# Kernel optimization log

Measured on AMD Instinct MI355X. Metric: run time of the kernel, lower is better.

Reference implementation:

```python
import functools
import jax, jax.numpy as jnp
from jax import lax
import numpy as np

D_MODEL = 2048
BATCH = 4
SEQ = 4096
DEPTH = 1
DEC_BATCH = 128
DEC_SEQ = 4
PAST_LEN = 16384

D_RNN = D_MODEL // 2
RNN_BLOCKS = 8
RNN_BLOCK = D_RNN // RNN_BLOCKS
CONV_W = 4
LRU_C = 8.0
HEAD_DIM = 64
N_Q_HEADS = D_MODEL // 2 // HEAD_DIM
N_KV_HEADS = 4
GROUP = N_Q_HEADS // N_KV_HEADS
WINDOW = 128
ROT_DIM = HEAD_DIM // 4
ROPE_THETA = 500000.0
N_KEYS = 128
N_EXPERTS = N_KEYS * N_KEYS
PEER_HEADS = 8
PEER_TOPK = 16
D_KEY = 256
PEER_CHUNK = 128
D_PLE = 256
EPS = 1e-6
NEG_INF = -1e30
IN_SIZES = [D_RNN, D_RNN, N_Q_HEADS * HEAD_DIM, N_KV_HEADS * HEAD_DIM, N_KV_HEADS * HEAD_DIM, D_MODEL, D_MODEL]
D_IN = sum(IN_SIZES)


def rmsnorm(x, g):
    xf = x.astype(jnp.float32)
    y = xf * lax.rsqrt(jnp.mean(xf * xf, axis=-1, keepdims=True) + EPS) * g.astype(jnp.float32)
    return y.astype(x.dtype)


def rope_partial(x, pos):
    half = ROT_DIM // 2
    inv = ROPE_THETA ** (-jnp.arange(0, ROT_DIM, 2, dtype=jnp.float32) / ROT_DIM)
    ang = pos.astype(jnp.float32)[:, None] * inv[None, :]
    cos = jnp.cos(ang)[:, None, :]
    sin = jnp.sin(ang)[:, None, :]
    xf = x.astype(jnp.float32)
    x1, x2 = xf[..., :half], xf[..., half:ROT_DIM]
    y = jnp.concatenate([x1 * cos - x2 * sin, x2 * cos + x1 * sin, xf[..., ROT_DIM:]], axis=-1)
    return y.astype(x.dtype)


def causal_conv(x, buf, w, b):
    T = x.shape[1]
    xp = jnp.concatenate([buf.astype(x.dtype), x], axis=1)
    y = b + sum(w[k] * xp[:, k:k + T] for k in range(CONV_W))
    return y, xp[:, xp.shape[1] - (CONV_W - 1):]


def linear_recurrence(a, b, h0):
    b = b.at[:, 0].add(a[:, 0] * h0)

    def combine(c1, c2):
        a1, b1 = c1
        a2, b2 = c2
        return a1 * a2, a2 * b1 + b2

    _, h = lax.associative_scan(combine, (a, b), axis=1)
    return h


def rglru(x, h0, pos, w_r, b_r, w_i, b_i, lam):
    B, T, _ = x.shape
    xb = x.reshape(B, T, RNN_BLOCKS, RNN_BLOCK)
    r = jax.nn.sigmoid((jnp.einsum('btnc,ncd->btnd', xb, w_r).reshape(B, T, D_RNN) + b_r).astype(jnp.float32))
    i = jax.nn.sigmoid((jnp.einsum('btnc,ncd->btnd', xb, w_i).reshape(B, T, D_RNN) + b_i).astype(jnp.float32))
    log_a = -LRU_C * r * jax.nn.softplus(-lam.astype(jnp.float32))
    a = jnp.exp(log_a)
    mult = jnp.where(pos[None, :, None] == 0, 1.0, jnp.sqrt(-jnp.expm1(2.0 * log_a)))
    h = linear_recurrence(a, mult * i * x.astype(jnp.float32), h0.astype(jnp.float32))
    return h.astype(x.dtype), h[:, -1]


def sink_attention(q, k, v, mask, sinks):
    s = jnp.einsum('bnqkgd,bnskd->bnkgqs', q.astype(jnp.float32), k.astype(jnp.float32)) * (HEAD_DIM ** -0.5)
    s = jnp.where(mask[None, :, None, None], s, NEG_INF)
    sk = sinks.astype(jnp.float32).reshape(N_KV_HEADS, GROUP)[None, None, :, :, None, None]
    m = jnp.maximum(jnp.max(s, axis=-1, keepdims=True), sk)
    p = jnp.exp(s - m)
    denom = jnp.sum(p, axis=-1, keepdims=True) + jnp.exp(sk - m)
    return jnp.einsum('bnkgqs,bnskd->bnqkgd', p / denom, v.astype(jnp.float32))


def swa_prompt(q, k, v, sinks):
    B, S = q.shape[:2]
    nb = S // WINDOW
    qb = q.reshape(B, nb, WINDOW, N_KV_HEADS, GROUP, HEAD_DIM)
    kb = k.reshape(B, nb, WINDOW, N_KV_HEADS, HEAD_DIM)
    vb = v.reshape(B, nb, WINDOW, N_KV_HEADS, HEAD_DIM)
    kk = jnp.concatenate([jnp.concatenate([jnp.zeros_like(kb[:, :1]), kb[:, :-1]], axis=1), kb], axis=2)
    vv = jnp.concatenate([jnp.concatenate([jnp.zeros_like(vb[:, :1]), vb[:, :-1]], axis=1), vb], axis=2)
    i = jnp.arange(WINDOW)[:, None]
    j = jnp.arange(2 * WINDOW)[None, :]
    d = WINDOW + i - j
    valid = (d >= 0) & (d < WINDOW)
    mask = jnp.where(jnp.arange(nb)[:, None, None] == 0, valid & (j >= WINDOW), valid)
    o = sink_attention(qb, kk, vv, mask, sinks).reshape(B, S, N_Q_HEADS * HEAD_DIM)
    keep = min(WINDOW, S)
    return o, k[:, S - keep:], v[:, S - keep:]


def swa_sample(q, k, v, sinks, cache_k, cache_v, past_len):
    B, T = q.shape[:2]
    w_buf = cache_k.shape[1]
    kk = jnp.concatenate([cache_k.astype(k.dtype), k], axis=1)
    vv = jnp.concatenate([cache_v.astype(v.dtype), v], axis=1)
    qpos = past_len + jnp.arange(T)
    kpos = past_len - w_buf + jnp.arange(w_buf + T)
    d = qpos[:, None] - kpos[None, :]
    mask = (d >= 0) & (d < WINDOW)
    o = sink_attention(q.reshape(B, 1, T, N_KV_HEADS, GROUP, HEAD_DIM), kk[:, None], vv[:, None], mask[None], sinks)
    o = o.reshape(B, T, N_Q_HEADS * HEAD_DIM)
    return o, kk[:, kk.shape[1] - w_buf:], vv[:, vv.shape[1] - w_buf:]


def peer(x, w_q, sub_keys, u, v):
    B, T, D = x.shape
    n = B * T
    xt = x.reshape(n, D)
    q = (xt @ w_q).reshape(n, PEER_HEADS, 2, D_KEY // 2)
    s = jnp.einsum('nhpd,hpkd->nhpk', q.astype(jnp.float32), sub_keys.astype(jnp.float32))
    s1, i1 = lax.top_k(s[:, :, 0], PEER_TOPK)
    s2, i2 = lax.top_k(s[:, :, 1], PEER_TOPK)
    cand = (s1[..., :, None] + s2[..., None, :]).reshape(n, PEER_HEADS, PEER_TOPK * PEER_TOPK)
    cidx = (i1[..., :, None] * N_KEYS + i2[..., None, :]).reshape(n, PEER_HEADS, PEER_TOPK * PEER_TOPK)
    top_s, sel = lax.top_k(cand, PEER_TOPK)
    idx = jnp.take_along_axis(cidx, sel, axis=-1)
    g = jax.nn.softmax(top_s, axis=-1)
    n_pad = -(-n // PEER_CHUNK) * PEER_CHUNK
    pad = n_pad - n
    nc = n_pad // PEER_CHUNK
    xc = jnp.pad(xt, ((0, pad), (0, 0))).reshape(nc, PEER_CHUNK, D)
    ic = jnp.pad(idx, ((0, pad), (0, 0), (0, 0))).reshape(nc, PEER_CHUNK, PEER_HEADS, PEER_TOPK)
    gc = jnp.pad(g, ((0, pad), (0, 0), (0, 0))).reshape(nc, PEER_CHUNK, PEER_HEADS, PEER_TOPK)

    def chunk(args):
        xb, ib, gb = args
        hb = jax.nn.gelu(jnp.einsum('chkd,cd->chk', u[ib], xb).astype(jnp.float32))
        return jnp.einsum('chk,chkd->cd', (hb * gb).astype(v.dtype), v[ib])

    out = lax.map(chunk, (xc, ic, gc))
    return out.reshape(n_pad, D)[:n].reshape(B, T, D).astype(x.dtype)


def decoder_layer(x, ple, pos, conv_buf, h0, attn_fn, norm_mix, w_in, conv_w, conv_b, w_rgate, b_rgate,
                  w_igate, b_igate, lru_lambda, w_proj_rnn, q_norm, k_norm, attn_sinks, w_proj_attn, w_out,
                  norm_ffn, w_peer_q, peer_sub_keys, peer_u, peer_v, w_ple, norm_ple, w_ple_gate):
    B, T, _ = x.shape
    n1 = rmsnorm(x, norm_mix)
    z = n1 @ w_in
    offs = np.cumsum(IN_SIZES)[:-1].tolist()
    xr, gr, q, k, v, ga, gb = jnp.split(z, offs, axis=-1)
    xr, conv_new = causal_conv(xr, conv_buf, conv_w, conv_b)
    hr, h_last = rglru(xr, h0, pos, w_rgate, b_rgate, w_igate, b_igate, lru_lambda)
    branch_a = (hr * jax.nn.gelu(gr)) @ w_proj_rnn
    q = rope_partial(rmsnorm(q.reshape(B, T, N_Q_HEADS, HEAD_DIM), q_norm), pos)
    k = rope_partial(rmsnorm(k.reshape(B, T, N_KV_HEADS, HEAD_DIM), k_norm), pos)
    v = v.reshape(B, T, N_KV_HEADS, HEAD_DIM)
    o, k_buf, v_buf = attn_fn(q, k, v, attn_sinks)
    branch_b = o.astype(x.dtype) @ w_proj_attn
    merged = jax.nn.sigmoid(ga) * branch_a + jax.nn.sigmoid(gb) * branch_b
    x = x + merged @ w_out
    x = x + peer(rmsnorm(x, norm_ffn), w_peer_q, peer_sub_keys, peer_u, peer_v)
    x = x + (ple @ w_ple) * jax.nn.sigmoid(rmsnorm(x, norm_ple) @ w_ple_gate)
    return x, conv_new, h_last, k_buf, v_buf


def setup_inputs(seed: int = 0) -> dict:
    key = jax.random.key(seed)
    ks = jax.random.split(key, 40)
    f32 = jnp.float32
    nrm = lambda k, shape, scale: jax.random.normal(k, shape, f32) * scale
    w_buf = min(WINDOW, PAST_LEN)
    a0 = jax.random.uniform(ks[20], (DEPTH, D_RNN), f32, 0.9, 0.999)
    return {
        "x_prompt": nrm(ks[0], (BATCH, SEQ, D_MODEL), 1.0),
        "x_sample": nrm(ks[1], (DEC_BATCH, DEC_SEQ, D_MODEL), 1.0),
        "p_prompt": nrm(ks[2], (DEPTH, BATCH, SEQ, D_PLE), 1.0),
        "p_sample": nrm(ks[3], (DEPTH, DEC_BATCH, DEC_SEQ, D_PLE), 1.0),
        "state_conv": nrm(ks[4], (DEPTH, DEC_BATCH, CONV_W - 1, D_RNN), 1.0),
        "state_rglru": nrm(ks[5], (DEPTH, DEC_BATCH, D_RNN), 0.5),
        "cache_k": nrm(ks[6], (DEPTH, DEC_BATCH, w_buf, N_KV_HEADS, HEAD_DIM), 1.0),
        "cache_v": nrm(ks[7], (DEPTH, DEC_BATCH, w_buf, N_KV_HEADS, HEAD_DIM), 1.0),
        "norm_mix": 1.0 + nrm(ks[8], (DEPTH, D_MODEL), 0.01),
        "w_in": nrm(ks[9], (DEPTH, D_MODEL, D_IN), D_MODEL ** -0.5),
        "conv_w": nrm(ks[10], (DEPTH, CONV_W, D_RNN), CONV_W ** -0.5),
        "conv_b": nrm(ks[11], (DEPTH, D_RNN), 0.01),
        "w_rgate": nrm(ks[12], (DEPTH, RNN_BLOCKS, RNN_BLOCK, RNN_BLOCK), RNN_BLOCK ** -0.5),
        "b_rgate": nrm(ks[13], (DEPTH, D_RNN), 0.01),
        "w_igate": nrm(ks[14], (DEPTH, RNN_BLOCKS, RNN_BLOCK, RNN_BLOCK), RNN_BLOCK ** -0.5),
        "b_igate": nrm(ks[15], (DEPTH, D_RNN), 0.01),
        "lru_lambda": jnp.log(a0) - jnp.log1p(-a0),
        "w_proj_rnn": nrm(ks[16], (DEPTH, D_RNN, D_MODEL), D_RNN ** -0.5),
        "q_norm": 1.0 + nrm(ks[17], (DEPTH, HEAD_DIM), 0.01),
        "k_norm": 1.0 + nrm(ks[18], (DEPTH, HEAD_DIM), 0.01),
        "attn_sinks": nrm(ks[19], (DEPTH, N_Q_HEADS), 0.5),
        "w_proj_attn": nrm(ks[21], (DEPTH, N_Q_HEADS * HEAD_DIM, D_MODEL), (N_Q_HEADS * HEAD_DIM) ** -0.5),
        "w_out": nrm(ks[22], (DEPTH, D_MODEL, D_MODEL), D_MODEL ** -0.5),
        "norm_ffn": 1.0 + nrm(ks[23], (DEPTH, D_MODEL), 0.01),
        "w_peer_q": nrm(ks[24], (DEPTH, D_MODEL, PEER_HEADS * D_KEY), D_MODEL ** -0.5),
        "peer_sub_keys": nrm(ks[25], (DEPTH, PEER_HEADS, 2, N_KEYS, D_KEY // 2), (D_KEY // 2) ** -0.5),
        "peer_u": nrm(ks[26], (DEPTH, N_EXPERTS, D_MODEL), D_MODEL ** -0.5),
        "peer_v": nrm(ks[27], (DEPTH, N_EXPERTS, D_MODEL), (PEER_HEADS * PEER_TOPK) ** -0.5),
        "w_ple": nrm(ks[28], (DEPTH, D_PLE, D_MODEL), D_PLE ** -0.5),
        "norm_ple": 1.0 + nrm(ks[29], (DEPTH, D_MODEL), 0.01),
        "w_ple_gate": nrm(ks[30], (DEPTH, D_MODEL, D_MODEL), D_MODEL ** -0.5),
    }

# ... rest of the reference not shown
```

## Files before the change

kernel.hip:

```cpp
#include <hip/hip_runtime.h>
#include <hip/hip_cooperative_groups.h>
#include <stdint.h>
#include <cstdio>
namespace cg = cooperative_groups;

#ifndef MEGA
#define MEGA 1
#endif

typedef unsigned short bf16_t;
using bf16x8 = __attribute__((ext_vector_type(8))) short;
using f32x16 = __attribute__((ext_vector_type(16))) float;
using u32x8 = __attribute__((ext_vector_type(8))) unsigned;
using u32x2 = __attribute__((ext_vector_type(2))) unsigned;

#define NTOK 16896
#define NPROMPT 16384
#define EPSF 1e-6f

#define OFF_R1   ((size_t)0)
#define OFF_ZR   (OFF_R1 + (size_t)69206016)
#define OFF_ZG   (OFF_ZR + (size_t)121110528)
#define OFF_W    (OFF_ZG + (size_t)138412032)
#define OFF_U    (OFF_W + (size_t)67108864)
// ... 110 lines not shown
  }
#define GL_STAGE(s, ko)                                                                                             \
  _Pragma("unroll") for (int i_ = 0; i_ < 4; i_++) {                                                                \
    __builtin_amdgcn_global_load_lds((const unsigned*)(A + aoff[i_] + (ko)),                                        \
                                     (unsigned*)(smem + (s) * 32768 + t * 16 + i_ * 4096), 16, 0, 0);               \
    __builtin_amdgcn_global_load_lds((const unsigned*)(B + boff[i_] + (ko)),                                        \
                                     (unsigned*)(smem + (s) * 32768 + 16384 + t * 16 + i_ * 4096), 16, 0, 0);       \
  }
  const int lane_off = ((fr * 64 + fq * 16) ^ ((fr >> 3) << 5));
  const int a_base = wm * 8192 + lane_off, b_base = 16384 + wn * 8192 + lane_off;
  __syncthreads();
  GL_STAGE(0, 0)
  const int nt = K >> 6;
  for (int kt = 0; kt < nt; kt++) {
    const int cur = kt & 1;
    __syncthreads();
    if (kt + 1 < nt) { GL_STAGE(cur ^ 1, (kt + 1) * 64) }
    const char* sb = smem + cur * 32768;
#pragma unroll
    for (int k2 = 0; k2 < 2; k2++) {
      bf16x8 af[4], bfr[4];
#pragma unroll
      for (int m = 0; m < 4; m++) af[m] = *(const bf16x8*)(sb + a_base + m * 2048 + k2 * 1024);
#pragma unroll
      for (int n = 0; n < 4; n++) bfr[n] = *(const bf16x8*)(sb + b_base + n * 2048 + k2 * 1024);
#pragma unroll
      for (int n = 0; n < 4; n++)
#pragma unroll
        for (int m = 0; m < 4; m++) acc[n][m] = __builtin_amdgcn_mfma_f32_16x16x32_bf16(bfr[n], af[m], acc[n][m], 0, 0, 0);
    }
  }
}
__device__ __forceinline__ void zero_acc4(f32x4 (&acc)[4][4]) {
#pragma unroll
  for (int i = 0; i < 4; i++)
#pragma unroll
    for (int j = 0; j < 4; j++) acc[i][j] = (f32x4){0.f, 0.f, 0.f, 0.f};
}
#define LROW2 (wm * 64 + (lane & 15))
#define LCOL2 (wn * 64 + (lane >> 4) * 4)

#define G3_STAGE_BYTES 40960
#define G3_B_OFF 24576
__device__ __forceinline__ void gemm_loop3(f32x4 (&acc)[4][6], const bf16_t* __restrict__ A, int lda,
                                           const bf16_t* __restrict__ B, int ldb, int K, char* smem) {
  const int t = threadIdx.x, lane = t & 63, w = t >> 6, wm = w >> 1, wn = w & 1;
  const int fr = lane & 15, fq = lane >> 4;
  unsigned aoff[6], boff[4];
#pragma unroll
  for (int i = 0; i < 6; i++) {
    int R, C;
    stage_rc(t * 16 + i * 4096, R, C);
    aoff[i] = R * lda + C;
    if (i < 4) { const int rho = R & 31, Rp = (R & ~31) + 8 * ((rho & 15) >> 2) + 4 * (rho >> 4) + (rho & 3); boff[i] = Rp * ldb + C; }
  }
#define G3_ISSUE(s, ko)                                                                                        \
  {                                                                                                            \
    char* sb_ = smem + (s) * G3_STAGE_BYTES + t * 16;                                                          \
    _Pragma("unroll") for (int i_ = 0; i_ < 6; i_++)                                                           \
        __builtin_amdgcn_global_load_lds((const unsigned*)(A + (unsigned)(aoff[i_] + (ko))), (unsigned*)(sb_ + i_ * 4096), 16, 0, 0); \
    _Pragma("unroll") for (int i_ = 0; i_ < 4; i_++)                                                           \
        __builtin_amdgcn_global_load_lds((const unsigned*)(B + (unsigned)(boff[i_] + (ko))), (unsigned*)(sb_ + G3_B_OFF + i_ * 4096), 16, 0, 0); \
  }
  const int lane_off = ((fr * 64 + fq * 16) ^ ((fr >> 3) << 5));
  const int a_base = wm * 12288 + lane_off, b_base = G3_B_OFF + wn * 8192 + lane_off;
  __syncthreads();
  const int nt = K >> 6;
  G3_ISSUE(0, 0)
  for (int kt = 0; kt < nt; kt++) {
    const int cur = kt & 1;
    __syncthreads();
    if (kt + 1 < nt) G3_ISSUE(cur ^ 1, (kt + 1) * 64)
    const char* sb = smem + cur * G3_STAGE_BYTES;
#pragma unroll
    for (int k2 = 0; k2 < 2; k2++) {
      bf16x8 af[6], bfr[4];
#pragma unroll
      for (int m = 0; m < 6; m++) af[m] = *(const bf16x8*)(sb + a_base + m * 2048 + k2 * 1024);
#pragma unroll
      for (int n = 0; n < 4; n++) bfr[n] = *(const bf16x8*)(sb + b_base + n * 2048 + k2 * 1024);
#pragma unroll
      for (int n = 0; n < 4; n++)
#pragma unroll
        for (int m = 0; m < 6; m++) acc[n][m] = __builtin_amdgcn_mfma_f32_16x16x32_bf16(bfr[n], af[m], acc[n][m], 0, 0, 0);
      __builtin_amdgcn_sched_barrier(0);
    }
  }
}
__device__ __forceinline__ void zero_acc6(f32x4 (&acc)[4][6]) {
#pragma unroll
  for (int i = 0; i < 4; i++)
#pragma unroll
    for (int j = 0; j < 6; j++) acc[i][j] = (f32x4){0.f, 0.f, 0.f, 0.f};
}
#define LROW3 (wm * 96 + (lane & 15))
#define LCOL8 (wn * 64 + (lane >> 4) * 8)

__device__ __forceinline__ void lds_gemm128(f32x16 (&acc)[2][2], const bf16_t (*A2)[136], const bf16_t (*B2)[136]) {
  const int t = threadIdx.x, lane = t & 63, w = t >> 6, wm = w >> 1, wn = w & 1;
  const int fr = lane & 31, fk = (lane >> 5) * 8;
#pragma unroll
  for (int kk = 0; kk < 8; kk++) {
    bf16x8 a0 = *(const bf16x8*)&A2[wm * 64 + fr][kk * 16 + fk];
    bf16x8 a1 = *(const bf16x8*)&A2[wm * 64 + 32 + fr][kk * 16 + fk];
    bf16x8 b0 = *(const bf16x8*)&B2[wn * 64 + fr][kk * 16 + fk];
    bf16x8 b1 = *(const bf16x8*)&B2[wn * 64 + 32 + fr][kk * 16 + fk];
    acc[0][0] = __builtin_amdgcn_mfma_f32_32x32x16_bf16(a0, b0, acc[0][0], 0, 0, 0);
    acc[0][1] = __builtin_amdgcn_mfma_f32_32x32x16_bf16(a0, b1, acc[0][1], 0, 0, 0);
    acc[1][0] = __builtin_amdgcn_mfma_f32_32x32x16_bf16(a1, b0, acc[1][0], 0, 0, 0);
    acc[1][1] = __builtin_amdgcn_mfma_f32_32x32x16_bf16(a1, b1, acc[1][1], 0, 0, 0);
  }
}
__device__ __forceinline__ void load_b2(bf16_t (*B2)[136], const bf16_t* __restrict__ src) {
  const int t = threadIdx.x;
#pragma unroll
  for (int i = 0; i < 8; i++) {
    int c = t + 256 * i, row = c >> 4, col = (c & 15) * 8;
    *(uint4*)&B2[row][col] = *(const uint4*)(src + row * 128 + col);
  }
}
__device__ __forceinline__ void zero_acc(f32x16 (&acc)[2][2]) {
#pragma unroll
  for (int i = 0; i < 2; i++)
#pragma unroll
    for (int j = 0; j < 2; j++)
#pragma unroll
      for (int r = 0; r < 16; r++) acc[i][j][r] = 0.f;
}
#define ACC_ROW(i, r) (wm * 64 + (i) * 32 + ((r) & 3) + 8 * ((r) >> 2) + 4 * (lane >> 5))
#define ACC_COL(j) (wn * 64 + (j) * 32 + (lane & 31))
#define EPI_VARS const int lane = threadIdx.x & 63, wm = threadIdx.x >> 7, wn = (threadIdx.x >> 6) & 1;
#define ROWC(i, r) ((i) * 32 + ((r) & 3) + 8 * ((r) >> 2))
#define LROW (wm * 64 + 4 * (lane >> 5))
#define LCOL (wn * 64 + (lane & 31))
__device__ __forceinline__ unsigned opaque_u(unsigned v) { asm volatile("" : "+v"(v)); return v; }

typedef float nt_f4 __attribute__((ext_vector_type(4)));
__device__ __forceinline__ float4 ld_nt4(const float* p) { nt_f4 v = __builtin_nontemporal_load((const nt_f4*)p); return make_float4(v.x, v.y, v.z, v.w); }
__device__ void transpose_tile(const float* __restrict__ src, int ld_src, bf16_t* __restrict__ dst, int ld_dst,
                               int k0, int n0, const float* __restrict__ kscale, char* smem) {
  float (*tile)[65] = (float (*)[65])smem;
  const int t = threadIdx.x;
  __syncthreads();
  const int n4 = (t & 15) * 4, kr = t >> 4;
#pragma unroll
  for (int i = 0; i < 4; i++) {
    int k = kr + 16 * i;
    float4 v = ld_nt4(src + (size_t)(k0 + k) * ld_src + n0 + n4);
    float s = kscale ? kscale[k0 + k] : 1.f;
// ... 83 lines not shown
    i -= N_SK;
    {
      int e = i * 256 + t;
      if (e < 4100 * 8) {
        int pi = e >> 3, fi = e & 7;
        int pos = pi < 4096 ? pi : 16384 + (pi - 4096);
        float inv = powf(500000.f, -(float)fi * 0.125f);
        float ang = (float)pos * inv;
        double tr = (double)ang * 0.15915494309189535;
        tr -= rint(tr);
        float fr = (float)tr;
        float2 cs; cs.x = __builtin_amdgcn_cosf(fr); cs.y = __builtin_amdgcn_sinf(fr);
        ((float2*)(p.ws + OFF_ROPE))[e] = cs;
      }
    }
  }
}

__device__ void phase_gemm1(CParams& p, char* smem) {
  EPI_VARS
  const bf16_t* A = (const bf16_t*)(p.ws + OFF_R1);
  const bf16_t* B = (const bf16_t*)(p.ws + OFF_W) + W_IN;
  bf16_t* zr = (bf16_t*)(p.ws + OFF_ZR);
  bf16_t* zg = (bf16_t*)(p.ws + OFF_ZG);
  const int x = blockIdx.x & 7, per = gridDim.x >> 3;
  if ((int)blockIdx.x >= per * 8) return;
  for (int q = blockIdx.x >> 3;; q += per) {
    int mt, nt;
    if (!tile_at(q, x, 4, 10, 22, 6, mt, nt)) break;
    f32x4 acc[4][6];
    zero_acc6(acc);
    gemm_loop3(acc, A + (size_t)mt * 192 * 2048, 2048, B + (size_t)nt * 128 * 2048, 2048, 2048, smem);
    const int n0 = nt * 128;
    const int act = (n0 < 1024) ? 0 : (n0 < 2048 ? 1 : (n0 < 3584 ? 0 : 2));
    bf16_t* dst; int ld, cb;
    if (n0 < 3584) { dst = zr; ld = 3584; cb = n0; } else { dst = zg; ld = 4096; cb = n0 - 3584; }
    if (act == 2) {
      uint4* gt = (uint4*)zg + ((size_t)(mt * 32 + (nt - 28)) * 12) * 256 + opaque_u(threadIdx.x);
#pragma unroll
      for (int mm = 0; mm < 6; mm++)
#pragma unroll
        for (int n2 = 0; n2 < 2; n2++) {
          uint4 o;
          o.x = pack2(sigmoidf_(acc[2 * n2][mm][0]), sigmoidf_(acc[2 * n2][mm][1]));
          o.y = pack2(sigmoidf_(acc[2 * n2][mm][2]), sigmoidf_(acc[2 * n2][mm][3]));
          o.z = pack2(sigmoidf_(acc[2 * n2 + 1][mm][0]), sigmoidf_(acc[2 * n2 + 1][mm][1]));
          o.w = pack2(sigmoidf_(acc[2 * n2 + 1][mm][2]), sigmoidf_(acc[2 * n2 + 1][mm][3]));
          gt[(mm * 2 + n2) * 256] = o;
        }
    } else {
      bf16_t* dt = dst + (size_t)mt * 192 * ld + cb;
      bf16_t (*T)[136] = (bf16_t (*)[136])smem;
      __syncthreads();
      const unsigned lrow = opaque_u(LROW3), lcol = opaque_u(LCOL8);
#pragma unroll
      for (int mm = 0; mm < 6; mm++)
#pragma unroll
        for (int g = 0; g < 2; g++) {
          float v[8];
#pragma unroll
          for (int j = 0; j < 4; j++) { v[j] = acc[2 * g][mm][j]; v[4 + j] = acc[2 * g + 1][mm][j]; }
          if (act == 1) {
#pragma unroll
            for (int j = 0; j < 8; j++) v[j] = gelu_tanh(v[j]);
          }
          *(uint4*)&T[lrow + mm * 16][lcol + g * 32] = pack8(v);
        }
      __syncthreads();
      const unsigned tt = opaque_u(threadIdx.x);
#pragma unroll
      for (int i = 0; i < 12; i++) {
        const unsigned c = tt + 256u * i, row = c >> 4, ch = (c & 15u) * 8u;
        *(uint4*)(dt + (size_t)row * ld + ch) = *(const uint4*)&T[row][ch];
      }
    }
  }
}

__device__ void rglru_tile(CParams& p, int mt, int jb, char* smem) {
  EPI_VARS
  bf16_t (*A2)[136] = (bf16_t (*)[136])smem;
  bf16_t (*B2)[136] = (bf16_t (*)[136])(smem + 34816);
  const bf16_t* zr = (const bf16_t*)(p.ws + OFF_ZR);
  const bf16_t* wsw = (const bf16_t*)(p.ws + OFF_W);
  float* a_arr = p.out;
  float* b_arr = p.out + (size_t)NTOK * 1024;
  const int t = threadIdx.x;
  const int c8 = (t & 15) * 8, r0 = t >> 4, ch0 = jb * 128 + c8;
  float cw[4][8], cbias[8];
#pragma unroll
  for (int k = 0; k < 4; k++)
#pragma unroll
    for (int j = 0; j < 8; j++) cw[k][j] = p.conv_w[k * 1024 + ch0 + j];
#pragma unroll
  for (int j = 0; j < 8; j++) cbias[j] = p.conv_b[ch0 + j];
  __syncthreads();
  for (int i = 0; i < 8; i++) {
    int r = r0 + 16 * i, tok = mt * 128 + r;
    float xc[8];
#pragma unroll
    for (int j = 0; j < 8; j++) xc[j] = cbias[j];
#pragma unroll
    for (int d = 0; d < 4; d++) {
      float xv[8];
      bool fromz, zero = false;
      int sidx = 0;
      if (tok < NPROMPT) { fromz = ((tok & 4095) >= d); zero = !fromz; }
      else { int s = tok - NPROMPT, dt = s & 3; fromz = (dt >= d); sidx = ((s >> 2) * 3 + (3 + dt - d)); }
      if (fromz) {
        uint4 u = *(const uint4*)(zr + (size_t)(tok - d) * 3584 + ch0);
        unpack8(u, xv);
      } else if (zero) {
#pragma unroll
        for (int j = 0; j < 8; j++) xv[j] = 0.f;
      } else {
        const float* sp = p.state_conv + (size_t)sidx * 1024 + ch0;
#pragma unroll
        for (int j = 0; j < 8; j++) xv[j] = sp[j];
      }
// ... 460 lines not shown
      float h = p.state_rglru[db * 1024 + ch];
#pragma unroll
      for (int dt = 0; dt < 4; dt++) {
        size_t tok = NPROMPT + db * 4 + dt;
        h = a_arr[tok * 1024 + ch] * h + b_arr[tok * 1024 + ch];
        float gg = bf2f(zr[tok * 3584 + 1024 + ch]);
        hg[tok * 1024 + ch] = f2bf(h * gg);
      }
      p.out[O_SRG + db * 1024 + ch] = h;
    }
  }
}

__device__ void phase_proj(CParams& p, char* smem) {
  EPI_VARS
  const bf16_t* hg = (const bf16_t*)(p.ws + OFF_R1);
  const bf16_t* ob = hg + (size_t)NTOK * 1024;
  const bf16_t* wsw = (const bf16_t*)(p.ws + OFF_W);
  const bf16_t* zg = (const bf16_t*)(p.ws + OFF_ZG);
  bf16_t* merged = (bf16_t*)(p.ws + OFF_ZR);
  const int x = blockIdx.x & 7, per = gridDim.x >> 3;
  if ((int)blockIdx.x >= per * 8) return;
  for (int q = blockIdx.x >> 3;; q += per) {
    int mt, nt;
    if (!tile_at(q, x, 1, 16, 88, 1, mt, nt)) break;
    f32x4 acc[4][6];
    zero_acc6(acc);
    gemm_loop3(acc, hg + (size_t)mt * 192 * 1024, 1024, wsw + W_RNN + (size_t)nt * 128 * 1024, 1024, 1024, smem);
    {
    const uint4* gat = (const uint4*)zg + ((size_t)(mt * 32 + nt) * 12) * 256 + opaque_u(threadIdx.x);
    uint4* ptl = (uint4*)p.out + ((size_t)(mt * 16 + nt) * 12) * 256 + opaque_u(threadIdx.x);
#pragma unroll
    for (int mm = 0; mm < 6; mm++)
#pragma unroll
      for (int n2 = 0; n2 < 2; n2++) {
        const uint4 g = gat[(mm * 2 + n2) * 256];
        uint4 o;
        o.x = pack2(acc[2 * n2][mm][0] * lo2f(g.x), acc[2 * n2][mm][1] * hi2f(g.x));
        o.y = pack2(acc[2 * n2][mm][2] * lo2f(g.y), acc[2 * n2][mm][3] * hi2f(g.y));
        o.z = pack2(acc[2 * n2 + 1][mm][0] * lo2f(g.z), acc[2 * n2 + 1][mm][1] * hi2f(g.z));
        o.w = pack2(acc[2 * n2 + 1][mm][2] * lo2f(g.w), acc[2 * n2 + 1][mm][3] * hi2f(g.w));
        ptl[(mm * 2 + n2) * 256] = o;
      }
    }
    zero_acc6(acc);
    gemm_loop3(acc, ob + (size_t)mt * 192 * 1024, 1024, wsw + W_ATT + (size_t)nt * 128 * 1024, 1024, 1024, smem);
    asm volatile("" ::: "memory");
    {
      bf16_t (*T)[136] = (bf16_t (*)[136])smem;
      __syncthreads();
      const uint4* gbt = (const uint4*)zg + ((size_t)(mt * 32 + 16 + nt) * 12) * 256 + opaque_u(threadIdx.x);
      const uint4* ptl = (const uint4*)p.out + ((size_t)(mt * 16 + nt) * 12) * 256 + opaque_u(threadIdx.x);
      bf16_t* mgt = merged + (size_t)mt * 192 * 2048 + nt * 128;
      const unsigned lrow = opaque_u(LROW3), lcol = opaque_u(LCOL8);
#pragma unroll
      for (int mm = 0; mm < 6; mm++)
#pragma unroll
        for (int n2 = 0; n2 < 2; n2++) {
          const uint4 g = gbt[(mm * 2 + n2) * 256];
          const uint4 pm = ptl[(mm * 2 + n2) * 256];
          uint4 o;
          o.x = pack2(lo2f(pm.x) + acc[2 * n2][mm][0] * lo2f(g.x), hi2f(pm.x) + acc[2 * n2][mm][1] * hi2f(g.x));
          o.y = pack2(lo2f(pm.y) + acc[2 * n2][mm][2] * lo2f(g.y), hi2f(pm.y) + acc[2 * n2][mm][3] * hi2f(g.y));
          o.z = pack2(lo2f(pm.z) + acc[2 * n2 + 1][mm][0] * lo2f(g.z), hi2f(pm.z) + acc[2 * n2 + 1][mm][1] * hi2f(g.z));
          o.w = pack2(lo2f(pm.w) + acc[2 * n2 + 1][mm][2] * lo2f(g.w), hi2f(pm.w) + acc[2 * n2 + 1][mm][3] * hi2f(g.w));
          *(uint4*)&T[lrow + mm * 16][lcol + n2 * 32] = o;
        }
      __syncthreads();
      const unsigned tt = opaque_u(threadIdx.x);
#pragma unroll
      for (int i = 0; i < 12; i++) {
        const unsigned c = tt + 256u * i, row = c >> 4, ch = (c & 15u) * 8u;
        *(uint4*)(mgt + (size_t)row * 2048 + ch) = *(const uint4*)&T[row][ch];
      }
    }
  }
}

__device__ void phase_wout(CParams& p, char* smem) {
  EPI_VARS
  const bf16_t* merged = (const bf16_t*)(p.ws + OFF_ZR);
  const bf16_t* wsw = (const bf16_t*)(p.ws + OFF_W);
  bf16_t* x1b = (bf16_t*)(p.ws + OFF_R1);
  const int x = blockIdx.x & 7, per = gridDim.x >> 3;
  if ((int)blockIdx.x >= per * 8) return;
  for (int q = blockIdx.x >> 3;; q += per) {
    int mt, nt;
    if (!tile_at(q, x, 1, 16, 88, 1, mt, nt)) break;
    f32x4 acc[4][6];
    zero_acc6(acc);
    gemm_loop3(acc, merged + (size_t)mt * 192 * 2048, 2048, wsw + W_OUT + (size_t)nt * 128 * 2048, 2048, 2048, smem);
    asm volatile("" ::: "memory");
    float* yt = p.out + O_Y + (size_t)mt * 192 * 2048 + nt * 128;
    bf16_t* xbt = x1b + (size_t)mt * 192 * 2048 + nt * 128;
    const unsigned lo = opaque_u(LROW3 * 2048 + LCOL8);
    const int colx = nt * 128 + LCOL8;
    bf16_t (*T)[136] = (bf16_t (*)[136])smem;
    __syncthreads();
    const unsigned lrow = opaque_u(LROW3), lcol = opaque_u(LCOL8);
#pragma unroll
    for (int mm = 0; mm < 6; mm++) {
      const float* xr = x_row(p, mt * 192 + LROW3 + mm * 16) + colx;
#pragma unroll
      for (int g = 0; g < 2; g++) {
        unsigned o = lo + (unsigned)(mm * 16 * 2048 + g * 32);
        float4 xa = *(const float4*)(xr + g * 32), xb = *(const float4*)(xr + g * 32 + 4);
        float4 va = make_float4(xa.x + acc[2 * g][mm][0], xa.y + acc[2 * g][mm][1], xa.z + acc[2 * g][mm][2], xa.w + acc[2 * g][mm][3]);
        float4 vb = make_float4(xb.x + acc[2 * g + 1][mm][0], xb.y + acc[2 * g + 1][mm][1], xb.z + acc[2 * g + 1][mm][2], xb.w + acc[2 * g + 1][mm][3]);
        *(float4*)(yt + o) = va;
        *(float4*)(yt + o + 4) = vb;
        *(uint4*)&T[lrow + mm * 16][lcol + g * 32] = make_uint4(pack2(va.x, va.y), pack2(va.z, va.w), pack2(vb.x, vb.y), pack2(vb.z, vb.w));
      }
    }
    __syncthreads();
    const unsigned tt = opaque_u(threadIdx.x);
#pragma unroll
    for (int i = 0; i < 12; i++) {
      const unsigned c = tt + 256u * i, row = c >> 4, ch = (c & 15u) * 8u;
      *(uint4*)(xbt + (size_t)row * 2048 + ch) = *(const uint4*)&T[row][ch];
    }
  }
}

__device__ void phase_pq(CParams& p, char* smem) {
  EPI_VARS
  const bf16_t* x1b = (const bf16_t*)(p.ws + OFF_R1);
  const bf16_t* wsw = (const bf16_t*)(p.ws + OFF_W);
  float* scores = (float*)(p.ws + OFF_ZG);
  bf16_t (*A2)[136] = (bf16_t (*)[136])smem;
  bf16_t (*B2)[136] = (bf16_t (*)[136])(smem + 34816);
  const int x = blockIdx.x & 7, per = gridDim.x >> 3;
  if ((int)blockIdx.x >= per * 8) return;
  for (int q = blockIdx.x >> 3;; q += per) {
    int mt, nt;
    if (!tile_at(q, x, 1, 16, 132, 1, mt, nt)) break;
    {
      f32x4 acc4[4][4];
      zero_acc4(acc4);
      gemm_loop(acc4, x1b + (size_t)mt * 128 * 2048, 2048, wsw + W_PQ + (size_t)nt * 128 * 2048, 2048, 2048, smem);
      __syncthreads();
#pragma unroll
      for (int mm = 0; mm < 4; mm++)
#pragma unroll
        for (int nn = 0; nn < 4; nn++)
          *(uint2*)&A2[LROW2 + mm * 16][LCOL2 + nn * 16] =
              make_uint2(pack2(acc4[nn][mm][0], acc4[nn][mm][1]), pack2(acc4[nn][mm][2], acc4[nn][mm][3]));
    }
    load_b2(B2, wsw + W_SK + (size_t)nt * 16384);
    __syncthreads();
    f32x16 acc[2][2];
    zero_acc(acc);
    lds_gemm128(acc, A2, B2);
    float* sct = scores + (size_t)mt * 128 * 2048 + nt * 128;
    float (*S)[132] = (float (*)[132])smem;
    __syncthreads();
    {
      const unsigned lrow = opaque_u(LROW), lcol = opaque_u(LCOL);
#pragma unroll
      for (int i = 0; i < 2; i++)
#pragma unroll
        for (int j = 0; j < 2; j++)
#pragma unroll
          for (int r = 0; r < 16; r++) S[lrow + ROWC(i, r)][lcol + j * 32] = acc[i][j][r];
    }
    __syncthreads();
    {
      const unsigned tt = opaque_u(threadIdx.x);
#pragma unroll
      for (int i = 0; i < 16; i++) {
        const unsigned c = tt + 256u * i, row = c >> 5, ch = (c & 31u) * 4u;
        *(float4*)(sct + (size_t)row * 2048 + ch) = *(const float4*)&S[row][ch];
      }
    }
  }
}

__device__ __forceinline__ unsigned f2key(float f) {
  unsigned u = __float_as_uint(f);
  return (u & 0x80000000u) ? ~u : (u | 0x80000000u);
}
#define WAVE_LDS_SYNC() asm volatile("s_waitcnt lgkmcnt(0)" ::: "memory")
template <int NV>
__device__ __forceinline__ void wave_top16(const unsigned (&key)[NV], bool (&sel)[NV], int (&pos)[NV], int lane) {
  unsigned prefix = 0;
  int bit = 31;
  bool done = false;
  {
    int c0 = 0, c1 = 0, c2 = 0, c3 = 0, c4 = 0, c5 = 0;
#pragma unroll
    for (int m = 0; m < NV; m++) {
      c0 += __popcll(__ballot(key[m] >= 0xBF000000u));
      c1 += __popcll(__ballot(key[m] >= 0xBF800000u));
      c2 += __popcll(__ballot(key[m] >= 0xC0000000u));
      c3 += __popcll(__ballot(key[m] >= 0xC0800000u));
      c4 += __popcll(__ballot(key[m] >= 0xC1000000u));
      c5 += __popcll(__ballot(key[m] >= 0xC1800000u));
    }
    if (c0 >= 16 && c5 < 16) {
      unsigned pf = 0xBF000000u; int cp = c0;
      if (c1 >= 16) { pf = 0xBF800000u; cp = c1; }
      if (c2 >= 16) { pf = 0xC0000000u; cp = c2; }
      if (c3 >= 16) { pf = 0xC0800000u; cp = c3; }
      if (c4 >= 16) { pf = 0xC1000000u; cp = c4; }
      prefix = pf;
      bit = 22;
      done = (cp == 16);
    }
  }
  for (; bit >= 0 && !done; --bit) {
    unsigned T = prefix | (1u << bit);
    int cnt = 0;
#pragma unroll
    for (int m = 0; m < NV; m++) cnt += __popcll(__ballot(key[m] >= T));
    if (cnt >= 16) prefix = T;
    if (cnt == 16) break;
  }
  const unsigned long long lt = (1ull << lane) - 1ull;
  int ngt = 0;
#pragma unroll
  for (int m = 0; m < NV; m++) ngt += __popcll(__ballot(key[m] > prefix));
  const int need = 16 - ngt;
  int eqb = 0, selb = 0;
#pragma unroll
  for (int m = 0; m < NV; m++) {
    bool gt = key[m] > prefix, eq = key[m] == prefix;
    unsigned long long em = __ballot(eq);
    int er = eqb + __popcll(em & lt);
    bool s = gt || (eq && er < need);
    unsigned long long sm = __ballot(s);
    sel[m] = s;
    pos[m] = selb + __popcll(sm & lt);
    eqb += __popcll(em);
    selb += __popcll(sm);
  }
}

__device__ void peer_token(CParams& p, int tok, char* smem) {
  const int t = threadIdx.x, lane = t & 63, w = t >> 6;
  float* s_sc = (float*)smem;
  float* s_part = s_sc + 2048;
  float* s_red = s_part + 8192;
  float* s_sel_s = s_red + 64;
  int* s_sel_i = (int*)(s_sel_s + 128);
  float* s_ew = (float*)(s_sel_i + 128);
  int* s_ei = (int*)(s_ew + 128);
  const float* scores = (const float*)(p.ws + OFF_ZG) + (size_t)tok * 2048;
  float* yrow = p.out + O_Y + (size_t)tok * 2048;
  __syncthreads();
  float4 xa = *(const float4*)(yrow + t * 8), xb = *(const float4*)(yrow + t * 8 + 4);
  float ss = xa.x * xa.x + xa.y * xa.y + xa.z * xa.z + xa.w * xa.w + xb.x * xb.x + xb.y * xb.y + xb.z * xb.z + xb.w * xb.w;
  ss = wave_sum(ss);
  if (lane == 0) s_red[w] = ss;
  *(float4*)(s_sc + t * 4) = *(const float4*)(scores + t * 4);
  *(float4*)(s_sc + 1024 + t * 4) = *(const float4*)(scores + 1024 + t * 4);
  __syncthreads();
  const float rs = rsqrtf((s_red[0] + s_red[1] + s_red[2] + s_red[3]) * (1.f / 2048.f) + EPSF);
  float xn[32];
#pragma unroll
  for (int c = 0; c < 2; c++)
#pragma unroll
    for (int q4 = 0; q4 < 4; q4++) {
      float4 a = *(const float4*)(yrow + c * 1024 + lane * 16 + q4 * 4);
      float4 g = *(const float4*)(p.norm_ffn + c * 1024 + lane * 16 + q4 * 4);
      xn[c * 16 + q4 * 4 + 0] = a.x * rs * g.x; xn[c * 16 + q4 * 4 + 1] = a.y * rs * g.y;
      xn[c * 16 + q4 * 4 + 2] = a.z * rs * g.z; xn[c * 16 + q4 * 4 + 3] = a.w * rs * g.w;
    }
  for (int hh = 0; hh < 2; hh++) {
    const int h = 2 * w + hh;
#pragma unroll
    for (int pp = 0; pp < 2; pp++) {
      const int base = (h * 2 + pp) * 128;
      float v[2] = {s_sc[base + lane], s_sc[base + 64 + lane]};
      unsigned key[2] = {f2key(v[0]), f2key(v[1])};
      bool sel[2]; int pos[2];
      wave_top16<2>(key, sel, pos, lane);
#pragma unroll
      for (int m = 0; m < 2; m++)
        if (sel[m]) { s_sel_s[(w * 2 + pp) * 16 + pos[m]] = v[m]; s_sel_i[(w * 2 + pp) * 16 + pos[m]] = lane + 64 * m; }
    }
    WAVE_LDS_SYNC();
    {
      float s2v = s_sel_s[(w * 2 + 1) * 16 + (lane & 15)];
      float cand[4]; unsigned key[4]; bool sel[4]; int pos[4];
#pragma unroll
      for (int m = 0; m < 4; m++) { cand[m] = s_sel_s[(w * 2) * 16 + (lane >> 4) + 4 * m] + s2v; key[m] = f2key(cand[m]); }
      wave_top16<4>(key, sel, pos, lane);
#pragma unroll
      for (int m = 0; m < 4; m++)
        if (sel[m]) {
          s_ew[h * 16 + pos[m]] = cand[m];
          s_ei[h * 16 + pos[m]] = s_sel_i[(w * 2) * 16 + (lane >> 4) + 4 * m] * 128 + s_sel_i[(w * 2 + 1) * 16 + (lane & 15)];
        }
    }
    WAVE_LDS_SYNC();
    {
      float val = s_ew[h * 16 + (lane & 15)] * rs;
      float m = val;
      m = fmaxf(m, __shfl_xor(m, 1)); m = fmaxf(m, __shfl_xor(m, 2)); m = fmaxf(m, __shfl_xor(m, 4)); m = fmaxf(m, __shfl_xor(m, 8));
      float e = __expf(val - m);
      float sum = e;
      sum += __shfl_xor(sum, 1); sum += __shfl_xor(sum, 2); sum += __shfl_xor(sum, 4); sum += __shfl_xor(sum, 8);
      if (lane < 16) s_ew[h * 16 + lane] = e / sum;
    }
    WAVE_LDS_SYNC();
  }
  float acc[32];
#pragma unroll
// ... 70 lines not shown
      rv[u][0] = vp[0]; rv[u][1] = vp[64];
      g[u] = gn[u];
    }
  }
#pragma unroll
  for (int c = 0; c < 2; c++) {
    float* d = s_part + w * 2048 + c * 1024 + lane * 16;
#pragma unroll
    for (int q4 = 0; q4 < 4; q4++)
      *(float4*)(d + q4 * 4) = make_float4(acc[c * 16 + q4 * 4 + 0], acc[c * 16 + q4 * 4 + 1], acc[c * 16 + q4 * 4 + 2], acc[c * 16 + q4 * 4 + 3]);
  }
  __syncthreads();
  float x2[8] = {xa.x, xa.y, xa.z, xa.w, xb.x, xb.y, xb.z, xb.w};
#pragma unroll
  for (int ww = 0; ww < 4; ww++) {
    float4 a = *(const float4*)(s_part + ww * 2048 + t * 8), b = *(const float4*)(s_part + ww * 2048 + t * 8 + 4);
    x2[0] += a.x; x2[1] += a.y; x2[2] += a.z; x2[3] += a.w; x2[4] += b.x; x2[5] += b.y; x2[6] += b.z; x2[7] += b.w;
  }
  *(float4*)(yrow + t * 8) = make_float4(x2[0], x2[1], x2[2], x2[3]);
  *(float4*)(yrow + t * 8 + 4) = make_float4(x2[4], x2[5], x2[6], x2[7]);
  float ss2 = 0.f;
#pragma unroll
  for (int j = 0; j < 8; j++) ss2 += x2[j] * x2[j];
  ss2 = wave_sum(ss2);
  if (lane == 0) s_red[8 + w] = ss2;
  __syncthreads();
  const float rs2 = rsqrtf((s_red[8] + s_red[9] + s_red[10] + s_red[11]) * (1.f / 2048.f) + EPSF);
  {
    const float* g = p.norm_ple + t * 8;
    float f[8];
#pragma unroll
    for (int j = 0; j < 8; j++) f[j] = x2[j] * rs2 * g[j];
    *(uint4*)((bf16_t*)(p.ws + OFF_ZR) + (size_t)tok * 2048 + t * 8) = pack8(f);
    ((bf16_t*)(p.ws + OFF_PLB))[(size_t)tok * 256 + t] = f2bf(ple_row(p, tok)[t]);
  }
}
__device__ void phase_peer(CParams& p, char* smem) {
  for (int tok = blockIdx.x; tok < NTOK; tok += gridDim.x) peer_token(p, tok, smem);
}

__device__ void phase_ple(CParams& p, char* smem) {
  EPI_VARS
  const bf16_t* plb = (const bf16_t*)(p.ws + OFF_PLB);
  const bf16_t* x2n = (const bf16_t*)(p.ws + OFF_ZR);
  const bf16_t* wsw = (const bf16_t*)(p.ws + OFF_W);
  const int x = blockIdx.x & 7, per = gridDim.x >> 3;
  if ((int)blockIdx.x >= per * 8) return;
  for (int q = blockIdx.x >> 3;; q += per) {
    int mt, nt;
    if (!tile_at(q, x, 1, 16, 88, 1, mt, nt)) break;
    f32x4 acc[4][6];
    zero_acc6(acc);
    gemm_loop3(acc, plb + (size_t)mt * 192 * 256, 256, wsw + W_PLE + (size_t)nt * 128 * 256, 256, 256, smem);
    {
    uint4* tmp = (uint4*)(p.ws + OFF_ZG) + ((size_t)(mt * 16 + nt) * 12) * 256 + opaque_u(threadIdx.x);
#pragma unroll
    for (int mm = 0; mm < 6; mm++)
#pragma unroll
      for (int n2 = 0; n2 < 2; n2++) {
        uint4 o;
        o.x = pack2(acc[2 * n2][mm][0], acc[2 * n2][mm][1]);
        o.y = pack2(acc[2 * n2][mm][2], acc[2 * n2][mm][3]);
        o.z = pack2(acc[2 * n2 + 1][mm][0], acc[2 * n2 + 1][mm][1]);
        o.w = pack2(acc[2 * n2 + 1][mm][2], acc[2 * n2 + 1][mm][3]);
        tmp[(mm * 2 + n2) * 256] = o;
      }
    }
    zero_acc6(acc);
    gemm_loop3(acc, x2n + (size_t)mt * 192 * 2048, 2048, wsw + W_GATE + (size_t)nt * 128 * 2048, 2048, 2048, smem);
    asm volatile("" ::: "memory");
    float* yt = p.out + O_Y + (size_t)mt * 192 * 2048 + nt * 128;
    const uint4* tmp = (const uint4*)(p.ws + OFF_ZG) + ((size_t)(mt * 16 + nt) * 12) * 256 + opaque_u(threadIdx.x);
    const unsigned lo = opaque_u(LROW3 * 2048 + LCOL8);
#pragma unroll
    for (int mm = 0; mm < 6; mm++)
#pragma unroll
      for (int n2 = 0; n2 < 2; n2++) {
        const uint4 a1 = tmp[(mm * 2 + n2) * 256];
#pragma unroll
        for (int h2 = 0; h2 < 2; h2++) {
          const int nn = 2 * n2 + h2;
          const unsigned alo = h2 ? a1.z : a1.x, ahi = h2 ? a1.w : a1.y;
          float4* yp = (float4*)(yt + lo + (unsigned)(mm * 16 * 2048 + n2 * 32 + h2 * 4));
          float4 y = *yp;
          y.x += lo2f(alo) * sigmoidf_(acc[nn][mm][0]);
          y.y += hi2f(alo) * sigmoidf_(acc[nn][mm][1]);
          y.z += lo2f(ahi) * sigmoidf_(acc[nn][mm][2]);
          y.w += hi2f(ahi) * sigmoidf_(acc[nn][mm][3]);
          *yp = y;
        }
      }
  }
}

#define XB_TMO      128
#define XB_XCNT(j)  (256  + 64 * (j))
#define XB_XSUB(j)  (1280 + 64 * (j))
#define XB_XGEN(j)  (2304 + 64 * (j))
#define XB_TOP      3328
#define XB_TOPGEN   3392
#define XB_SPIN_CAP (1u << 22)
__device__ __forceinline__ unsigned xb_ld(unsigned* p) { return __hip_atomic_load(p, __ATOMIC_RELAXED, __HIP_MEMORY_SCOPE_AGENT); }
__device__ __forceinline__ unsigned xb_add(unsigned* p, unsigned v) { return __hip_atomic_fetch_add(p, v, __ATOMIC_RELAXED, __HIP_MEMORY_SCOPE_AGENT); }
__device__ __forceinline__ unsigned xb_xcc_id() { return (unsigned)__builtin_amdgcn_s_getreg((3 << 11) | 20) & 0xFu; }
#define XB_SPIN(cond, bar) do { unsigned _sp = 0; while (cond) { __builtin_amdgcn_s_sleep(1); \
    if ((++_sp & 255u) == 0u) { if (xb_ld(&(bar)[XB_TMO])) break; if (_sp > XB_SPIN_CAP) { atomicAdd(&(bar)[XB_TMO], 1u); break; } } } } while (0)

__device__ __forceinline__ void xcd_barrier_post(unsigned* bar) {
  if (threadIdx.x == 0) (void)xb_add(&bar[XB_XCNT(xb_xcc_id())], 1u);
}
__device__ __noinline__ void xcd_sync(unsigned* bar) {
  asm volatile("s_waitcnt vmcnt(0)" ::: "memory");
  __syncthreads();
  if (threadIdx.x == 0) {
    __builtin_amdgcn_s_waitcnt(0);
    const unsigned x = xb_xcc_id();
    unsigned packed = bar[3456 + blockIdx.x];
    unsigned nloc = packed & 0xffffu, nx = packed >> 16;
    if (nloc == 0u) {
      const unsigned G = gridDim.x;
      unsigned sum, cnt, mine, sp = 0u;
      for (;;) {
        sum = 0u; cnt = 0u; mine = 0u;
#pragma unroll
        for (unsigned j = 0; j < 16; ++j) { const unsigned c = xb_ld(&bar[XB_XCNT(j)]); sum += c; cnt += (c > 0u) ? 1u : 0u; mine = (j == x) ? c : mine; }
        if (sum == G) break;
        __builtin_amdgcn_s_sleep(1);
        if ((++sp & 255u) == 0u) { if (xb_ld(&bar[XB_TMO])) break; if (sp > XB_SPIN_CAP) { atomicAdd(&bar[XB_TMO], 1u); break; } }
      }
      nloc = mine > 0u ? mine : 1u; nx = cnt > 0u ? cnt : 1u;
      bar[3456 + blockIdx.x] = nloc | (nx << 16);
    }
    const unsigned old = xb_add(&bar[XB_XSUB(x)], 1u);
    const unsigned gen = old / nloc;
    if (old + 1u == (gen + 1u) * nloc) {
      __builtin_amdgcn_fence(__ATOMIC_RELEASE, "agent");
// ... 63 lines not shown
```

Baseline: 3.113 ms.

## Drop B-row permutation in gemm_loop3 and store PEER scores as bf16

Removes the row permutation applied to B tile loads in gemm_loop3. Epilogues are changed to the natural MFMA column mapping (LCOL2) and write 8-byte chunks to LDS and global memory instead of 16-byte chunks. Separately, the PEER product-key score matrix is now written and read as bf16 rather than fp32, which halves that intermediate's memory traffic at some cost in precision for the top-k selection. Narrower stores may cost store efficiency, and bf16 scores can change which experts are selected when scores are close.

```diff
diff --git a/kernel.hip b/kernel.hip
--- a/kernel.hip
+++ b/kernel.hip
@@ -186,7 +186,7 @@
     int R, C;
     stage_rc(t * 16 + i * 4096, R, C);
     aoff[i] = R * lda + C;
-    if (i < 4) { const int rho = R & 31, Rp = (R & ~31) + 8 * ((rho & 15) >> 2) + 4 * (rho >> 4) + (rho & 3); boff[i] = Rp * ldb + C; }
+    if (i < 4) boff[i] = R * ldb + C;
   }
 #define G3_ISSUE(s, ko)                                                                                        \
   {                                                                                                            \
@@ -228,7 +228,6 @@
     for (int j = 0; j < 6; j++) acc[i][j] = (f32x4){0.f, 0.f, 0.f, 0.f};
 }
 #define LROW3 (wm * 96 + (lane & 15))
-#define LCOL8 (wn * 64 + (lane >> 4) * 8)
 
 __device__ __forceinline__ void lds_gemm128(f32x16 (&acc)[2][2], const bf16_t (*A2)[136], const bf16_t (*B2)[136]) {
   const int t = threadIdx.x, lane = t & 63, w = t >> 6, wm = w >> 1, wn = w & 1;
@@ -418,19 +417,18 @@
       bf16_t* dt = dst + (size_t)mt * 192 * ld + cb;
       bf16_t (*T)[136] = (bf16_t (*)[136])smem;
       __syncthreads();
-      const unsigned lrow = opaque_u(LROW3), lcol = opaque_u(LCOL8);
+      const unsigned lrow = opaque_u(LROW3), lcol = opaque_u(LCOL2);
 #pragma unroll
       for (int mm = 0; mm < 6; mm++)
 #pragma unroll
-        for (int g = 0; g < 2; g++) {
-          float v[8];
-#pragma unroll
-          for (int j = 0; j < 4; j++) { v[j] = acc[2 * g][mm][j]; v[4 + j] = acc[2 * g + 1][mm][j]; }
-          if (act == 1) {
-#pragma unroll
-            for (int j = 0; j < 8; j++) v[j] = gelu_tanh(v[j]);
+        for (int nn = 0; nn < 4; nn++) {
+          float v[4];
+#pragma unroll
+          for (int j = 0; j < 4; j++) {
+            v[j] = acc[nn][mm][j];
+            if (act == 1) v[j] = gelu_tanh(v[j]);
           }
-          *(uint4*)&T[lrow + mm * 16][lcol + g * 32] = pack8(v);
+          *(uint2*)&T[lrow + mm * 16][lcol + nn * 16] = make_uint2(pack2(v[0], v[1]), pack2(v[2], v[3]));
         }
       __syncthreads();
       const unsigned tt = opaque_u(threadIdx.x);
@@ -997,19 +995,19 @@
       const uint4* gbt = (const uint4*)zg + ((size_t)(mt * 32 + 16 + nt) * 12) * 256 + opaque_u(threadIdx.x);
       const uint4* ptl = (const uint4*)p.out + ((size_t)(mt * 16 + nt) * 12) * 256 + opaque_u(threadIdx.x);
       bf16_t* mgt = merged + (size_t)mt * 192 * 2048 + nt * 128;
-      const unsigned lrow = opaque_u(LROW3), lcol = opaque_u(LCOL8);
+      const unsigned lrow = opaque_u(LROW3), lcol = opaque_u(LCOL2);
 #pragma unroll
       for (int mm = 0; mm < 6; mm++)
 #pragma unroll
         for (int n2 = 0; n2 < 2; n2++) {
           const uint4 g = gbt[(mm * 2 + n2) * 256];
           const uint4 pm = ptl[(mm * 2 + n2) * 256];
-          uint4 o;
-          o.x = pack2(lo2f(pm.x) + acc[2 * n2][mm][0] * lo2f(g.x), hi2f(pm.x) + acc[2 * n2][mm][1] * hi2f(g.x));
-          o.y = pack2(lo2f(pm.y) + acc[2 * n2][mm][2] * lo2f(g.y), hi2f(pm.y) + acc[2 * n2][mm][3] * hi2f(g.y));
-          o.z = pack2(lo2f(pm.z) + acc[2 * n2 + 1][mm][0] * lo2f(g.z), hi2f(pm.z) + acc[2 * n2 + 1][mm][1] * hi2f(g.z));
-          o.w = pack2(lo2f(pm.w) + acc[2 * n2 + 1][mm][2] * lo2f(g.w), hi2f(pm.w) + acc[2 * n2 + 1][mm][3] * hi2f(g.w));
-          *(uint4*)&T[lrow + mm * 16][lcol + n2 * 32] = o;
+          *(uint2*)&T[lrow + mm * 16][lcol + (2 * n2) * 16] =
+              make_uint2(pack2(lo2f(pm.x) + acc[2 * n2][mm][0] * lo2f(g.x), hi2f(pm.x) + acc[2 * n2][mm][1] * hi2f(g.x)),
+                         pack2(lo2f(pm.y) + acc[2 * n2][mm][2] * lo2f(g.y), hi2f(pm.y) + acc[2 * n2][mm][3] * hi2f(g.y)));
+          *(uint2*)&T[lrow + mm * 16][lcol + (2 * n2 + 1) * 16] =
+              make_uint2(pack2(lo2f(pm.z) + acc[2 * n2 + 1][mm][0] * lo2f(g.z), hi2f(pm.z) + acc[2 * n2 + 1][mm][1] * hi2f(g.z)),
+                         pack2(lo2f(pm.w) + acc[2 * n2 + 1][mm][2] * lo2f(g.w), hi2f(pm.w) + acc[2 * n2 + 1][mm][3] * hi2f(g.w)));
         }
       __syncthreads();
       const unsigned tt = opaque_u(threadIdx.x);
@@ -1035,26 +1033,23 @@
     f32x4 acc[4][6];
     zero_acc6(acc);
     gemm_loop3(acc, merged + (size_t)mt * 192 * 2048, 2048, wsw + W_OUT + (size_t)nt * 128 * 2048, 2048, 2048, smem);
-    asm volatile("" ::: "memory");
     float* yt = p.out + O_Y + (size_t)mt * 192 * 2048 + nt * 128;
     bf16_t* xbt = x1b + (size_t)mt * 192 * 2048 + nt * 128;
-    const unsigned lo = opaque_u(LROW3 * 2048 + LCOL8);
-    const int colx = nt * 128 + LCOL8;
+    const unsigned lo = opaque_u(LROW3 * 2048 + LCOL2);
+    const int colx = nt * 128 + LCOL2;
     bf16_t (*T)[136] = (bf16_t (*)[136])smem;
     __syncthreads();
-    const unsigned lrow = opaque_u(LROW3), lcol = opaque_u(LCOL8);
+    const unsigned lrow = opaque_u(LROW3), lcol = opaque_u(LCOL2);
 #pragma unroll
     for (int mm = 0; mm < 6; mm++) {
       const float* xr = x_row(p, mt * 192 + LROW3 + mm * 16) + colx;
 #pragma unroll
-      for (int g = 0; g < 2; g++) {
-        unsigned o = lo + (unsigned)(mm * 16 * 2048 + g * 32);
-        float4 xa = *(const float4*)(xr + g * 32), xb = *(const float4*)(xr + g * 32 + 4);
-        float4 va = make_float4(xa.x + acc[2 * g][mm][0], xa.y + acc[2 * g][mm][1], xa.z + acc[2 * g][mm][2], xa.w + acc[2 * g][mm][3]);
-        float4 vb = make_float4(xb.x + acc[2 * g + 1][mm][0], xb.y + acc[2 * g + 1][mm][1], xb.z + acc[2 * g + 1][mm][2], xb.w + acc[2 * g + 1][mm][3]);
-        *(float4*)(yt + o) = va;
-        *(float4*)(yt + o + 4) = vb;
-        *(uint4*)&T[lrow + mm * 16][lcol + g * 32] = make_uint4(pack2(va.x, va.y), pack2(va.z, va.w), pack2(vb.x, vb.y), pack2(vb.z, vb.w));
+      for (int nn = 0; nn < 4; nn++) {
+        unsigned o = lo + (unsigned)(mm * 16 * 2048 + nn * 16);
+        float4 xv = *(const float4*)(xr + nn * 16);
+        float4 v = make_float4(xv.x + acc[nn][mm][0], xv.y + acc[nn][mm][1], xv.z + acc[nn][mm][2], xv.w + acc[nn][mm][3]);
+        *(float4*)(yt + o) = v;
+        *(uint2*)&T[lrow + mm * 16][lcol + nn * 16] = make_uint2(pack2(v.x, v.y), pack2(v.z, v.w));
       }
     }
     __syncthreads();
@@ -1096,8 +1091,8 @@
     f32x16 acc[2][2];
     zero_acc(acc);
     lds_gemm128(acc, A2, B2);
-    float* sct = scores + (size_t)mt * 128 * 2048 + nt * 128;
-    float (*S)[132] = (float (*)[132])smem;
+    bf16_t* sct = (bf16_t*)scores + (size_t)mt * 128 * 2048 + nt * 128;
+    bf16_t (*S)[136] = (bf16_t (*)[136])smem;
     __syncthreads();
     {
       const unsigned lrow = opaque_u(LROW), lcol = opaque_u(LCOL);
@@ -1106,15 +1101,15 @@
 #pragma unroll
         for (int j = 0; j < 2; j++)
 #pragma unroll
-          for (int r = 0; r < 16; r++) S[lrow + ROWC(i, r)][lcol + j * 32] = acc[i][j][r];
+          for (int r = 0; r < 16; r++) S[lrow + ROWC(i, r)][lcol + j * 32] = f2bf(acc[i][j][r]);
     }
     __syncthreads();
     {
       const unsigned tt = opaque_u(threadIdx.x);
 #pragma unroll
-      for (int i = 0; i < 16; i++) {
-        const unsigned c = tt + 256u * i, row = c >> 5, ch = (c & 31u) * 4u;
-        *(float4*)(sct + (size_t)row * 2048 + ch) = *(const float4*)&S[row][ch];
+      for (int i = 0; i < 8; i++) {
+        const unsigned c = tt + 256u * i, row = c >> 4, ch = (c & 15u) * 8u;
+        *(uint4*)(sct + (size_t)row * 2048 + ch) = *(const uint4*)&S[row][ch];
       }
     }
   }
@@ -1189,15 +1184,19 @@
   int* s_sel_i = (int*)(s_sel_s + 128);
   float* s_ew = (float*)(s_sel_i + 128);
   int* s_ei = (int*)(s_ew + 128);
-  const float* scores = (const float*)(p.ws + OFF_ZG) + (size_t)tok * 2048;
+  const bf16_t* scores = (const bf16_t*)(p.ws + OFF_ZG) + (size_t)tok * 2048;
   float* yrow = p.out + O_Y + (size_t)tok * 2048;
   __syncthreads();
   float4 xa = *(const float4*)(yrow + t * 8), xb = *(const float4*)(yrow + t * 8 + 4);
   float ss = xa.x * xa.x + xa.y * xa.y + xa.z * xa.z + xa.w * xa.w + xb.x * xb.x + xb.y * xb.y + xb.z * xb.z + xb.w * xb.w;
   ss = wave_sum(ss);
   if (lane == 0) s_red[w] = ss;
-  *(float4*)(s_sc + t * 4) = *(const float4*)(scores + t * 4);
-  *(float4*)(s_sc + 1024 + t * 4) = *(const float4*)(scores + 1024 + t * 4);
+  {
+    float sf[8];
+    unpack8(*(const uint4*)(scores + t * 8), sf);
+    *(float4*)(s_sc + t * 8) = make_float4(sf[0], sf[1], sf[2], sf[3]);
+    *(float4*)(s_sc + t * 8 + 4) = make_float4(sf[4], sf[5], sf[6], sf[7]);
+  }
   __syncthreads();
   const float rs = rsqrtf((s_red[0] + s_red[1] + s_red[2] + s_red[3]) * (1.f / 2048.f) + EPSF);
   float xn[32];
@@ -1374,7 +1373,6 @@
     f32x4 acc[4][6];
     zero_acc6(acc);
     gemm_loop3(acc, plb + (size_t)mt * 192 * 256, 256, wsw + W_PLE + (size_t)nt * 128 * 256, 256, 256, smem);
-    {
     uint4* tmp = (uint4*)(p.ws + OFF_ZG) + ((size_t)(mt * 16 + nt) * 12) * 256 + opaque_u(threadIdx.x);
 #pragma unroll
     for (int mm = 0; mm < 6; mm++)
@@ -1387,13 +1385,11 @@
         o.w = pack2(acc[2 * n2 + 1][mm][2], acc[2 * n2 + 1][mm][3]);
         tmp[(mm * 2 + n2) * 256] = o;
       }
-    }
     zero_acc6(acc);
     gemm_loop3(acc, x2n + (size_t)mt * 192 * 2048, 2048, wsw + W_GATE + (size_t)nt * 128 * 2048, 2048, 2048, smem);
     asm volatile("" ::: "memory");
     float* yt = p.out + O_Y + (size_t)mt * 192 * 2048 + nt * 128;
-    const uint4* tmp = (const uint4*)(p.ws + OFF_ZG) + ((size_t)(mt * 16 + nt) * 12) * 256 + opaque_u(threadIdx.x);
-    const unsigned lo = opaque_u(LROW3 * 2048 + LCOL8);
+    const unsigned lo = opaque_u(LROW3 * 2048 + LCOL2);
 #pragma unroll
     for (int mm = 0; mm < 6; mm++)
 #pragma unroll
@@ -1403,7 +1399,7 @@
         for (int h2 = 0; h2 < 2; h2++) {
           const int nn = 2 * n2 + h2;
           const unsigned alo = h2 ? a1.z : a1.x, ahi = h2 ? a1.w : a1.y;
-          float4* yp = (float4*)(yt + lo + (unsigned)(mm * 16 * 2048 + n2 * 32 + h2 * 4));
+          float4* yp = (float4*)(yt + lo + (unsigned)(mm * 16 * 2048 + nn * 16));
           float4 y = *yp;
           y.x += lo2f(alo) * sigmoidf_(acc[nn][mm][0]);
           y.y += hi2f(alo) * sigmoidf_(acc[nn][mm][1]);
```

Measured after the change: 3.091 ms. No clear change (-0.7%).
